# Optimization experiments

Measured on AMD Instinct MI355X. Metric: run time of the kernel, lower is better.

The kernel has to match this reference:

```python
import math
import jax
import jax.numpy as jnp
from jax import lax
import numpy as np

D_MODEL = 4096
BATCH = 2
SEQ = 8192
DEPTH = 2

EPS = 1e-6
SSD_W = 2048
SSD_HEAD_DIM = 64
SSD_HEADS = SSD_W // SSD_HEAD_DIM
SSD_GROUPS = 8
SSD_STATE = 128
SSD_CONV = 4
SSD_CHUNK = 128
SSD_CONV_DIM = SSD_W + 2 * SSD_GROUPS * SSD_STATE
SWA_W = 1024
SWA_HEAD_DIM = 64
SWA_HEADS = SWA_W // SWA_HEAD_DIM
SWA_KV_HEADS = 4
WINDOW = 128
REL_BUCKETS = 32
REL_MAX_DIST = 128
GLA_W = 1024
GLA_HEADS = 4
GLA_DV = GLA_W // GLA_HEADS
GLA_DK = GLA_DV // 2
GLA_K_TOT = GLA_HEADS * GLA_DK
GLA_RANK = 16
GLA_TAU = 16.0
GLA_CHUNK = 64
D_MIX = SSD_W + SWA_W + GLA_W
D_FF = 11008
FFN_CONV = 3
SPLIT_SIZES = (SSD_W, SSD_CONV_DIM, SSD_HEADS,
               SWA_W, SWA_KV_HEADS * SWA_HEAD_DIM, SWA_KV_HEADS * SWA_HEAD_DIM,
               GLA_K_TOT, GLA_K_TOT, GLA_W, GLA_W, GLA_RANK)
D_IN = sum(SPLIT_SIZES)


def rmsnorm(x, w):
    xf = x.astype(jnp.float32)
    y = xf * lax.rsqrt(jnp.mean(xf * xf, axis=-1, keepdims=True) + EPS)
    return (y * w.astype(jnp.float32)).astype(x.dtype)


def causal_dwconv(x, w, b):
    K = w.shape[0]
    S = x.shape[1]
    xp = jnp.pad(x, ((0, 0), (K - 1, 0), (0, 0)))
    y = b
    for i in range(K):
        y = y + xp[:, i:i + S] * w[i]
    return y


def t5_bucket(dist):
    max_exact = REL_BUCKETS // 2
    d = jnp.maximum(dist.astype(jnp.float32), 1.0)
    large = max_exact + (jnp.log(d / max_exact) / math.log(REL_MAX_DIST / max_exact)
                         * (REL_BUCKETS - max_exact)).astype(jnp.int32)
    large = jnp.minimum(large, REL_BUCKETS - 1)
    return jnp.where(dist < max_exact, dist, large)


def t5_window_bias(rel_bias):
    qi = jnp.arange(WINDOW)[:, None]
    kj = jnp.arange(2 * WINDOW)[None, :]
    dist = jnp.clip(qi + WINDOW - kj, 0, WINDOW - 1)
    b = rel_bias[t5_bucket(dist)]
    b = jnp.transpose(b, (2, 0, 1))
    return b.reshape(SWA_KV_HEADS, SWA_HEADS // SWA_KV_HEADS, WINDOW, 2 * WINDOW).astype(jnp.float32)


def ssd_chunked(x, dt, A, Bm, Cm):
    b, s, h, p = x.shape
    g, n = Bm.shape[2], Bm.shape[3]
    r = h // g
    L = SSD_CHUNK
    c = s // L
    xd = (x * dt[..., None]).reshape(b, c, L, g, r, p)
    a_cs = jnp.cumsum((dt * A).reshape(b, c, L, g, r), axis=2)
    Bc = Bm.reshape(b, c, L, g, n)
    Cc = Cm.reshape(b, c, L, g, n)
    tril = jnp.tril(jnp.ones((L, L), bool))
    seg = a_cs[:, :, :, None] - a_cs[:, :, None, :]
    decay = jnp.exp(jnp.where(tril[:, :, None, None], seg, -jnp.inf))
    cb = jnp.einsum('bclgn,bcsgn->bclsg', Cc, Bc)
    y_diag = jnp.einsum('bclsgr,bcsgrp->bclgrp', cb[..., None] * decay, xd)
    decay_to_end = jnp.exp(a_cs[:, :, -1:] - a_cs)
    states = jnp.einsum('bcsgn,bcsgrp->bcgrpn', Bc, xd * decay_to_end[..., None])
    chunk_decay = jnp.exp(a_cs[:, :, -1])

    def step(hs, inp):
        st, dec = inp
        return hs * dec[..., None, None] + st, hs

    h0 = jnp.zeros((b, g, r, p, n), jnp.float32)
    _, prev = lax.scan(step, h0, (jnp.moveaxis(states, 1, 0), jnp.moveaxis(chunk_decay, 1, 0)))
    prev = jnp.moveaxis(prev, 0, 1)
    y_off = jnp.einsum('bclgn,bcgrpn->bclgrp', Cc, prev) * jnp.exp(a_cs)[..., None]
    return (y_diag + y_off).reshape(b, s, h, p)


def ssd_mixer(z, xbc, dt_raw, conv_w, conv_b, dt_bias, a_log, d_skip, norm_w):
    Bsz, S, _ = z.shape
    f32 = jnp.float32
    xbc = jax.nn.silu(causal_dwconv(xbc, conv_w, conv_b))
    xs, Bm, Cm = jnp.split(xbc, [SSD_W, SSD_W + SSD_GROUPS * SSD_STATE], axis=-1)
    xs = xs.astype(f32).reshape(Bsz, S, SSD_HEADS, SSD_HEAD_DIM)
    Bm = Bm.astype(f32).reshape(Bsz, S, SSD_GROUPS, SSD_STATE)
    Cm = Cm.astype(f32).reshape(Bsz, S, SSD_GROUPS, SSD_STATE)
    dt = jax.nn.softplus(dt_raw.astype(f32) + dt_bias.astype(f32))
    A = -jnp.exp(a_log.astype(f32))
    y = ssd_chunked(xs, dt, A, Bm, Cm) + xs * d_skip.astype(f32)[:, None]
    y = y.reshape(Bsz, S, SSD_W) * jax.nn.silu(z.astype(f32))
    yg = y.reshape(Bsz, S, SSD_GROUPS, SSD_W // SSD_GROUPS)
    yg = yg * lax.rsqrt(jnp.mean(yg * yg, axis=-1, keepdims=True) + EPS)
    return (yg.reshape(Bsz, S, SSD_W) * norm_w.astype(f32)).astype(z.dtype)


def swa_mixer(q, k, v, sinks, bias, norm_w):
    Bsz, S, _ = q.shape
    W = WINDOW
    nb = S // W
    G = SWA_HEADS // SWA_KV_HEADS
    f32 = jnp.float32
    qb = q.reshape(Bsz, nb, W, SWA_KV_HEADS, G, SWA_HEAD_DIM)
    k = k.reshape(Bsz, S, SWA_KV_HEADS, SWA_HEAD_DIM)
    v = v.reshape(Bsz, S, SWA_KV_HEADS, SWA_HEAD_DIM)

    def band(t):
        prev = jnp.pad(t, ((0, 0), (W, 0), (0, 0), (0, 0)))[:, :S]
        shp = (Bsz, nb, W, SWA_KV_HEADS, SWA_HEAD_DIM)
        return jnp.concatenate([prev.reshape(shp), t.reshape(shp)], axis=2)

    kb, vb = band(k), band(v)
    s = jnp.einsum('bnqhgd,bnkhd->bnhgqk', qb, kb).astype(f32) * (SWA_HEAD_DIM ** -0.5) + bias
    qi = jnp.arange(W)[:, None]
    kj = jnp.arange(2 * W)[None, :]
    dist = qi + W - kj
    valid = (dist >= 0) & (dist < W)
    valid_blk = jnp.where((jnp.arange(nb) == 0)[:, None, None], valid & (kj >= W), valid)
    s = jnp.where(valid_blk[None, :, None, None], s, -jnp.inf)
    sk = sinks.astype(f32).reshape(SWA_KV_HEADS, G)[None, None, :, :, None, None]
    m = jnp.maximum(jnp.max(s, axis=-1, keepdims=True), sk)
    p = jnp.exp(s - m)
    p = p / (jnp.sum(p, axis=-1, keepdims=True) + jnp.exp(sk - m))
    o = jnp.einsum('bnhgqk,bnkhd->bnqhgd', p.astype(v.dtype), vb).reshape(Bsz, S, SWA_W)
    return rmsnorm(o, norm_w)


def gla_mixer(q, k, v, g_out, g_lr, w_gate, b_gate, norm_w):
    Bsz, S, _ = q.shape
    L = GLA_CHUNK
    c = S // L
    f32 = jnp.float32
    log_a = jax.nn.log_sigmoid(g_lr.astype(f32) @ w_gate.astype(f32) + b_gate.astype(f32)) / GLA_TAU
    shp_k = (Bsz, c, L, GLA_HEADS, GLA_DK)
    q = q.astype(f32).reshape(shp_k) * (GLA_DK ** -0.5)
    k = k.astype(f32).reshape(shp_k)
    v = v.astype(f32).reshape(Bsz, c, L, GLA_HEADS, GLA_DV)
    b_cum = jnp.cumsum(log_a.reshape(shp_k), axis=2)
    q_dec = q * jnp.exp(b_cum)
    k_inv = k * jnp.exp(-b_cum)
    causal = jnp.tril(jnp.ones((L, L), bool))
    att = jnp.where(causal, jnp.einsum('bclhk,bcshk->bchls', q_dec, k_inv), 0.0)
    o = jnp.einsum('bchls,bcshv->bclhv', att, v)
    k_end = k * jnp.exp(b_cum[:, :, -1:] - b_cum)
    states = jnp.einsum('bcshk,bcshv->bchkv', k_end, v)
    decay = jnp.exp(b_cum[:, :, -1])

    def step(st_c, inp):
        st, dec = inp
        return st_c * dec[..., None] + st, st_c

    s0 = jnp.zeros((Bsz, GLA_HEADS, GLA_DK, GLA_DV), f32)
    _, prev = lax.scan(step, s0, (jnp.moveaxis(states, 1, 0), jnp.moveaxis(decay, 1, 0)))
    prev = jnp.moveaxis(prev, 0, 1)
    o = o + jnp.einsum('bclhk,bchkv->bclhv', q_dec, prev)
    o = o.reshape(Bsz, S, GLA_HEADS, GLA_DV)
    o = o * lax.rsqrt(jnp.mean(o * o, axis=-1, keepdims=True) + EPS) * norm_w.astype(f32)
    o = o.reshape(Bsz, S, GLA_W) * jax.nn.silu(g_out.astype(f32))
    return o.astype(g_out.dtype)


def setup_inputs(seed: int = 0) -> dict:
    key = jax.random.key(seed)
    ks = jax.random.split(key, 24)
    f32 = jnp.float32
    Ld = DEPTH

    def nrm(k, shape, scale):
        return jax.random.normal(k, shape, f32) * scale

    def gain(k, shape):
        return 1.0 + 0.02 * jax.random.normal(k, shape, f32)

    dt0 = jnp.exp(jax.random.uniform(ks[5], (Ld, SSD_HEADS), f32, math.log(1e-3), math.log(1e-1)))
    dt_bias = dt0 + jnp.log(-jnp.expm1(-dt0))
    a_log = jnp.log(jax.random.uniform(ks[6], (Ld, SSD_HEADS), f32, 1.0, 16.0))
    return {
        "x": nrm(ks[0], (BATCH, SEQ, D_MODEL), 1.0),
        "attn_norm": gain(ks[1], (Ld, D_MODEL)),
        "w_in": nrm(ks[2], (Ld, D_MODEL, D_IN), D_MODEL ** -0.5),
        "ssd_conv_w": nrm(ks[3], (Ld, SSD_CONV, SSD_CONV_DIM), SSD_CONV ** -0.5),
        "ssd_conv_b": nrm(ks[4], (Ld, SSD_CONV_DIM), 0.02),
        "ssd_dt_bias": dt_bias,
        "ssd_a_log": a_log,
        "ssd_d": 1.0 + 0.1 * jax.random.normal(ks[7], (Ld, SSD_HEADS), f32),
        "ssd_norm": gain(ks[8], (Ld, SSD_W)),
        "swa_sinks": nrm(ks[9], (Ld, SWA_HEADS), 1.0),
        "swa_norm": gain(ks[10], (Ld, SWA_W)),
        "gla_w_gate": nrm(ks[11], (Ld, GLA_RANK, GLA_K_TOT), GLA_RANK ** -0.5),
        "gla_b_gate": nrm(ks[12], (Ld, GLA_K_TOT), 0.5),
        "gla_norm": gain(ks[13], (Ld, GLA_DV)),
        "w_out": nrm(ks[14], (Ld, D_MIX, D_MODEL), D_MIX ** -0.5),
        "ffn_norm": gain(ks[15], (Ld, D_MODEL)),
        "w_gate": nrm(ks[16], (Ld, D_MODEL, D_FF), D_MODEL ** -0.5),
        "w_up": nrm(ks[17], (Ld, D_MODEL, D_FF), D_MODEL ** -0.5),
        "ffn_conv_w": nrm(ks[18], (Ld, FFN_CONV, D_FF), FFN_CONV ** -0.5),
        "ffn_conv_b": nrm(ks[19], (Ld, D_FF), 0.02),
        "w_down": nrm(ks[20], (Ld, D_FF, D_MODEL), D_FF ** -0.5),
        "rel_bias": nrm(ks[21], (REL_BUCKETS, SWA_HEADS), 0.5),
        "final_norm": gain(ks[22], (D_MODEL,)),
    }


def reference(x, attn_norm, w_in, ssd_conv_w, ssd_conv_b, ssd_dt_bias, ssd_a_log, ssd_d, ssd_norm,
              swa_sinks, swa_norm, gla_w_gate, gla_b_gate, gla_norm, w_out, ffn_norm, w_gate, w_up,
              ffn_conv_w, ffn_conv_b, w_down, rel_bias, final_norm):
    bias = t5_window_bias(rel_bias)
    split_at = [int(i) for i in np.cumsum(SPLIT_SIZES)[:-1]]
    for l in range(DEPTH):
        h = rmsnorm(x, attn_norm[l])
        proj = h @ w_in[l]
        (z, xbc, dt_raw, sq, sk, sv, gq, gk, gv, gg, glr) = jnp.split(proj, split_at, axis=-1)
        y_a = ssd_mixer(z, xbc, dt_raw, ssd_conv_w[l], ssd_conv_b[l], ssd_dt_bias[l],
                        ssd_a_log[l], ssd_d[l], ssd_norm[l])
        y_b = swa_mixer(sq, sk, sv, swa_sinks[l], bias, swa_norm[l])
        y_c = gla_mixer(gq, gk, gv, gg, glr, gla_w_gate[l], gla_b_gate[l], gla_norm[l])
        x = x + jnp.concatenate([y_a, y_b, y_c], axis=-1) @ w_out[l]
        h = rmsnorm(x, ffn_norm[l])
        gate = causal_dwconv(h @ w_gate[l], ffn_conv_w[l], ffn_conv_b[l])
        x = x + (jax.nn.silu(gate) * (h @ w_up[l])) @ w_down[l]
    return rmsnorm(x, final_norm)
```

## Files before the change

### kernel.hip

```cpp
#include <hip/hip_runtime.h>
#include <cstdio>
#include <cstdint>
namespace pg8 {
#define PG8_LAS __attribute__((address_space(3)))
typedef unsigned short bf16_t;
typedef short bf16x8 __attribute__((ext_vector_type(8)));
typedef float f32x4 __attribute__((ext_vector_type(4)));
typedef unsigned u32x4 __attribute__((ext_vector_type(4)));
constexpr int BM = 256, BK = 64, HALF = 128, HTB = HALF * BK * 2  , STAGE_BYTES = 8 * HTB, NXCD = 8, WGM = 8;

__host__ __device__ __forceinline__ int lds_byte(int r, int c) { const int st = (r >> 4) * 2 + (c >> 5), rr = r & 15, cc = c & 31, ob = rr * 64 + cc * 2; return st * 1024 + (ob ^ (((ob >> 9) & 1) << 5)); }
__host__ __device__ __forceinline__ void stage_rc(int b, int& R, int& C) { const int st = b / 1024, sb = b % 1024, swz = sb ^ (((sb >> 9) & 1) << 5); R = (st >> 1) * 16 + swz / 64; C = (st & 1) * 32 + (swz % 64) / 2; }
__host__ __device__ __forceinline__ int perm32(int rho) { const int n = rho >> 4, i = rho & 15; return 8 * (i >> 2) + 4 * n + (i & 3); }

struct Unit { int pm, pn; };
struct Gemm { const bf16_t* A; const bf16_t* Bt; int M, N, K; };

struct StaticOrder {
    int nM, nN, nwg, G, c, wgm;
    __host__ __device__ void init(int M, int N, int G_, int c_, int wgm_ = WGM) { nM = M / BM; nN = N / BM; nwg = nM * nN; G = G_; c = c_; wgm = wgm_; }
    __host__ __device__ bool next(int i, Unit& u) const {
        const long L = (long)i * G + c; if (L >= nwg) return false;
        int wgid = (int)L; { const int q = nwg / NXCD, r = nwg % NXCD, xcd = wgid % NXCD, off = wgid / NXCD; wgid = (xcd < r ? xcd * (q + 1) : r * (q + 1) + (xcd - r) * q) + off; }
        const int nig = wgm * nN, gid = wgid / nig, fm = gid * wgm, gsz = (nM - fm) < wgm ? (nM - fm) : wgm;
// ... 316 lines not shown
#define LDS_WAIT() asm volatile("s_waitcnt lgkmcnt(0)" ::: "memory")
__device__ __forceinline__ unsigned f2bf(float f) { unsigned u = __builtin_bit_cast(unsigned, f); return (u + 0x7fffu + ((u >> 16) & 1u)) >> 16; }
__device__ __forceinline__ unsigned pk2(float lo, float hi) { return pg8::cvt_pk_bf16(lo, hi); }
__device__ __forceinline__ float bflo(unsigned w) { return __uint_as_float(w << 16); }
__device__ __forceinline__ float bfhi(unsigned w) { return __uint_as_float(w & 0xffff0000u); }
__device__ __forceinline__ float bf1(bf16 h) { return __uint_as_float((unsigned)h << 16); }
__device__ __forceinline__ float silu_f(float x) { return x * __builtin_amdgcn_rcpf(1.f + __expf(-x)); }
__device__ __forceinline__ float wave_sum(float v) {
#pragma unroll
    for (int o = 1; o < 64; o <<= 1) v += __shfl_xor(v, o);
    return v;
}
template <int CTRL> __device__ __forceinline__ float dpp_f(float v) { return __int_as_float(__builtin_amdgcn_update_dpp(0, __float_as_int(v), CTRL, 0xf, 0xf, false)); }
__device__ __forceinline__ float row16_sum(float v) { v += dpp_f<0xB1>(v); v += dpp_f<0x4E>(v); v += dpp_f<0x124>(v); v += dpp_f<0x128>(v); return v; }
__device__ __forceinline__ float pair_sum(float v) { return v + dpp_f<0xB1>(v); }
#define XB_TMO      128
#define XB_XCNT(j)  (256  + 64 * (j))
#define XB_XSUB(j)  (1280 + 64 * (j))
#define XB_XGEN(j)  (2304 + 64 * (j))
#define XB_TOP      3328
#define XB_TOPGEN   3392
#define XCD_BAR_WORDS 3456
#define XB_SPIN_CAP (1u << 18)

__device__ __forceinline__ unsigned xb_ld(unsigned* p)              { return __hip_atomic_load(p, __ATOMIC_RELAXED, __HIP_MEMORY_SCOPE_AGENT); }
__device__ __forceinline__ unsigned xb_add(unsigned* p, unsigned v) { return __hip_atomic_fetch_add(p, v, __ATOMIC_RELAXED, __HIP_MEMORY_SCOPE_AGENT); }
__device__ __forceinline__ unsigned xb_xcc_id() { return (unsigned)__builtin_amdgcn_s_getreg((3 << 11) | 20) & 0xFu; }
#define XB_SPIN(cond, bar) do { unsigned _sp = 0; while (cond) { __builtin_amdgcn_s_sleep(1); \
    if ((++_sp & 255u) == 0u) { if (xb_ld(&(bar)[XB_TMO])) break; if (_sp > XB_SPIN_CAP) { atomicAdd(&(bar)[XB_TMO], 1u); break; } } } } while (0)

struct XcdBarrier {
    unsigned* bar; unsigned x;
    volatile LAS unsigned* st;
};

__device__ __forceinline__ XcdBarrier xcd_barrier_post(unsigned* bar, volatile LAS unsigned* st) {
    XcdBarrier b; b.bar = bar; b.x = xb_xcc_id(); b.st = st;
    if (threadIdx.x == 0) (void)xb_add(&bar[XB_XCNT(b.x)], 1u);
    return b;
}
__device__ __forceinline__ void xcd_barrier_complete(unsigned* bar, unsigned x, unsigned& nloc, unsigned& nx) {
    const unsigned G = gridDim.x * gridDim.y * gridDim.z;
    unsigned sum, cnt, mine, sp = 0u;
    for (;;) {
        sum = 0u; cnt = 0u; mine = 0u;
#pragma unroll
        for (unsigned j = 0; j < 16; ++j) { const unsigned c = xb_ld(&bar[XB_XCNT(j)]); sum += c; cnt += (c > 0u) ? 1u : 0u; mine = (j == x) ? c : mine; }
        if (sum == G) break;
        __builtin_amdgcn_s_sleep(1);
        if ((++sp & 255u) == 0u) { if (xb_ld(&bar[XB_TMO])) break; if (sp > XB_SPIN_CAP) { atomicAdd(&bar[XB_TMO], 1u); break; } }
    }
    nloc = mine > 0u ? mine : 1u; nx = cnt > 0u ? cnt : 1u;
}

__device__ __forceinline__ void xcd_barrier(const XcdBarrier& b) {
    asm volatile("s_waitcnt vmcnt(0)" ::: "memory");
    __syncthreads();
    if (threadIdx.x == 0) {
        unsigned* bar = b.bar;
        __builtin_amdgcn_s_waitcnt(0);
        unsigned nloc = b.st[0], nx = b.st[1];
        if (nloc == 0u) { xcd_barrier_complete(bar, b.x, nloc, nx); b.st[0] = nloc; b.st[1] = nx; }
        const unsigned old = xb_add(&bar[XB_XSUB(b.x)], 1u);
        const unsigned gen = old / nloc;
        if (old + 1u == (gen + 1u) * nloc) {
            __builtin_amdgcn_fence(__ATOMIC_RELEASE, "agent");
            asm volatile("s_waitcnt vmcnt(0)" ::: "memory");
            const unsigned og = xb_add(&bar[XB_TOP], 1u);
            const unsigned tg = og / nx;
            if (og + 1u == (tg + 1u) * nx) xb_add(&bar[XB_TOPGEN], 1u);
            else XB_SPIN(xb_ld(&bar[XB_TOPGEN]) == tg, bar);
            __builtin_amdgcn_fence(__ATOMIC_ACQUIRE, "agent");
            xb_add(&bar[XB_XGEN(b.x)], 1u);
            asm volatile("s_waitcnt vmcnt(0)" ::: "memory");
        } else {
            XB_SPIN(xb_ld(&bar[XB_XGEN(b.x)]) == gen, bar);
            __builtin_amdgcn_fence(__ATOMIC_ACQUIRE, "agent");
            asm volatile("s_waitcnt vmcnt(0)" ::: "memory");
        }
    }
    __syncthreads();
}

struct Args { const float* in[N_IN]; float* out; unsigned char* ws; int ph_lo, ph_hi, li, pad; };
struct Ctx {
    LAS unsigned char* lds;
    int tid, lane, wave, G, bid;
    const float* const* in; float* out; unsigned char* ws;
};
__device__ const unsigned char T5_BUCKET[128] = {0, 1, 2, 3, 4, 5, 6, 7, 8, 9, 10, 11, 12, 13, 14, 15, 16, 16, 16, 17, 17, 18, 18, 18, 19, 19, 19, 20, 20, 20, 20, 21, 21, 21, 21, 22, 22, 22, 22, 22, 23, 23, 23, 23, 23, 23, 24, 24, 24, 24, 24, 24, 25, 25, 25, 25, 25, 25, 25, 26, 26, 26, 26, 26, 26, 26, 26, 27, 27, 27, 27, 27, 27, 27, 27, 27, 27, 28, 28, 28, 28, 28, 28, 28, 28, 28, 28, 29, 29, 29, 29, 29, 29, 29, 29, 29, 29, 29, 29, 30, 30, 30, 30, 30, 30, 30, 30, 30, 30, 30, 30, 30, 30, 31, 31, 31, 31, 31, 31, 31, 31, 31, 31, 31, 31, 31, 31, 31};

struct TItem { const float* src; bf16* dst; int N, K, nvalid; };
constexpr int CV_NITEMS = 32 * 86 * 3 + 32 * 32 + 86 * 32;
__device__ __forceinline__ TItem titem_decode(Ctx& C, int l, int it) {
    constexpr int I_IN = 32 * 86, I_OUT = 32 * 32, I_G = 32 * 86;
    TItem t; int r = it, kb, nb;
    if (r < I_IN) { kb = r / 86; nb = r % 86; t.N = DIN; t.K = DM; t.src = C.in[I_W_IN] + (size_t)l * DM * DIN; t.dst = (bf16*)(C.ws + WS_WIN) + (size_t)(128 * nb) * DM; }
    else if ((r -= I_IN) < I_OUT) { kb = r / 32; nb = r % 32; t.N = DM; t.K = DM; t.src = C.in[I_W_OUT] + (size_t)l * DM * DM; t.dst = (bf16*)(C.ws + WS_WOUT) + (size_t)(128 * nb) * DM; }
    else if ((r -= I_OUT) < I_G) { kb = r / 86; nb = r % 86; t.N = DFF; t.K = DM; t.src = C.in[I_W_GATE] + (size_t)l * DM * DFF; t.dst = (bf16*)(C.ws + WS_WGU) + (size_t)(256 * nb) * DM; }
    else if ((r -= I_G) < I_G) { kb = r / 86; nb = r % 86; t.N = DFF; t.K = DM; t.src = C.in[I_W_UP] + (size_t)l * DM * DFF; t.dst = (bf16*)(C.ws + WS_WGU) + (size_t)(256 * nb + 128) * DM; }
    else { r -= I_G; kb = r / 32; nb = r % 32; t.N = DM; t.K = DFF; t.src = C.in[I_W_DOWN] + (size_t)l * DFF * DM; t.dst = (bf16*)(C.ws + WS_WDN) + (size_t)(128 * nb) * DFF; }
    t.src += (size_t)(128 * kb) * t.N + 128 * nb; t.dst += 128 * kb;
    const int rem = t.N - 128 * nb; t.nvalid = rem >= 128 ? 128 : (rem > 0 ? rem : 0);
    return t;
}
__device__ __forceinline__ void titem_load(const TItem& t, f32x4 (&v)[8], int wave, int lane) {
    const bool nv = 4 * (lane & 31) < t.nvalid; const float* p = t.src + (size_t)(16 * wave + 2 * (lane >> 5)) * t.N + 4 * (lane & 31);
#pragma unroll
    for (int i = 0; i < 4; ++i) { v[2 * i] = nv ? *(const GAS f32x4*)(p + (size_t)(4 * i) * t.N) : (f32x4){0.f, 0.f, 0.f, 0.f}; v[2 * i + 1] = nv ? *(const GAS f32x4*)(p + (size_t)(4 * i + 1) * t.N) : (f32x4){0.f, 0.f, 0.f, 0.f}; }
}
__device__ __forceinline__ void titem_store(const TItem& t, const f32x4 (&v)[8], LAS unsigned* T, int tid, int wave, int lane) {
    __syncthreads();
    { const int kd = 8 * wave + (lane >> 5);
#pragma unroll
      for (int i = 0; i < 4; ++i)
#pragma unroll
          for (int e = 0; e < 4; ++e) T[(4 * (lane & 31) + e) * 65 + ((kd + 2 * i) ^ ((lane & 31) >> 3))] = pg8::cvt_pk_bf16(v[2 * i][e], v[2 * i + 1][e]); }
    __syncthreads();
    const int ch = tid & 15;
#pragma unroll
    for (int ps = 0; ps < 4; ++ps) { const int n = 32 * ps + (tid >> 4); const LAS unsigned* s = T + n * 65 + 4 * ch;
        v4u o; o.x = s[0 ^ ps]; o.y = s[1 ^ ps]; o.z = s[2 ^ ps]; o.w = s[3 ^ ps];
        *(GAS v4u*)(t.dst + (size_t)n * t.K + 8 * ch) = o; }
}
__device__ __forceinline__ void convert_weights(Ctx& C, int l, int lo, int hi) {
    LAS unsigned* T = (LAS unsigned*)C.lds;
    int it = lo + C.bid;
    if (it < hi) {
        TItem cur = titem_decode(C, l, it); f32x4 va[8], vb[8];
        titem_load(cur, va, C.wave, C.lane);
        for (;;) {
            int nx = it + C.G; TItem tn = cur; const bool hn = nx < hi;
            if (hn) { tn = titem_decode(C, l, nx); titem_load(tn, vb, C.wave, C.lane); }
            titem_store(cur, va, T, C.tid, C.wave, C.lane);
            if (!hn) break;
            nx += C.G; const bool hn2 = nx < hi; TItem t2 = tn;
            if (hn2) { t2 = titem_decode(C, l, nx); titem_load(t2, va, C.wave, C.lane); }
            titem_store(tn, vb, T, C.tid, C.wave, C.lane);
            if (!hn2) break;
            cur = t2; it = nx;
        }
    }
    __syncthreads();
}
constexpr int CV_DN_LO = CV_NITEMS - 86 * 32, CV_UP_LO = CV_DN_LO - 32 * 86, CV_A_ITEMS = CV_UP_LO;
__device__ __forceinline__ float row_ssq(const f32x4 (&v)[16]) { float ss = 0.f;
#pragma unroll
    for (int j = 0; j < 16; ++j) ss += (v[j].x * v[j].x + v[j].y * v[j].y) + (v[j].z * v[j].z + v[j].w * v[j].w);
    return ss; }
__device__ __forceinline__ void rmsnorm_phase(Ctx& C, const float* X, const float* w, bf16* H) {
    const int gw = C.bid * NWAVES + C.wave, NGW = C.G * NWAVES, lane = C.lane;
    const GAS f32x4* wr = (const GAS f32x4*)w + lane;
    for (int m = gw; m < M; m += 2 * NGW) {
        const int m2 = m + NGW; const bool h2 = m2 < M;
        const GAS f32x4* x0 = (const GAS f32x4*)(X + (size_t)m * DM) + lane; const GAS f32x4* x1 = (const GAS f32x4*)(X + (size_t)(h2 ? m2 : m) * DM) + lane;
        f32x4 v0[16], v1[16];
#pragma unroll
        for (int j = 0; j < 16; ++j) v0[j] = x0[64 * j];
#pragma unroll
        for (int j = 0; j < 16; ++j) v1[j] = x1[64 * j];
        const float r0 = 1.f / sqrtf(wave_sum(row_ssq(v0)) * (1.f / DM) + EPS), r1 = 1.f / sqrtf(wave_sum(row_ssq(v1)) * (1.f / DM) + EPS);
        GAS v2u* o0 = (GAS v2u*)(H + (size_t)m * DM) + lane; GAS v2u* o1 = (GAS v2u*)(H + (size_t)m2 * DM) + lane;
#pragma unroll
        for (int j = 0; j < 16; ++j) { const f32x4 g = wr[64 * j]; v2u o; o.x = pk2(v0[j].x * r0 * g.x, v0[j].y * r0 * g.y); o.y = pk2(v0[j].z * r0 * g.z, v0[j].w * r0 * g.w); o0[64 * j] = o;
            if (h2) { v2u p; p.x = pk2(v1[j].x * r1 * g.x, v1[j].y * r1 * g.y); p.y = pk2(v1[j].z * r1 * g.z, v1[j].w * r1 * g.w); o1[64 * j] = p; } }
    }
}
__device__ __forceinline__ float row_ssq8(const v4u (&v)[8]) { float ss = 0.f;
#pragma unroll
    for (int j = 0; j < 8; ++j) { const float a0 = bflo(v[j].x), a1 = bfhi(v[j].x), a2 = bflo(v[j].y), a3 = bfhi(v[j].y), a4 = bflo(v[j].z), a5 = bfhi(v[j].z), a6 = bflo(v[j].w), a7 = bfhi(v[j].w);
        ss += ((a0 * a0 + a1 * a1) + (a2 * a2 + a3 * a3)) + ((a4 * a4 + a5 * a5) + (a6 * a6 + a7 * a7)); }
    return ss; }
__device__ __forceinline__ void rmsnorm_phase_b(Ctx& C, const bf16* X, const float* w, bf16* H) {
    const int gw = C.bid * NWAVES + C.wave, NGW = C.G * NWAVES, lane = C.lane;
    for (int m = gw; m < M; m += 2 * NGW) {
        const int m2 = m + NGW; const bool h2 = m2 < M;
        const GAS v4u* x0 = (const GAS v4u*)(X + (size_t)m * DM) + lane; const GAS v4u* x1 = (const GAS v4u*)(X + (size_t)(h2 ? m2 : m) * DM) + lane;
        v4u v0[8], v1[8];
#pragma unroll
        for (int j = 0; j < 8; ++j) v0[j] = x0[64 * j];
#pragma unroll
        for (int j = 0; j < 8; ++j) v1[j] = x1[64 * j];
        const float r0 = 1.f / sqrtf(wave_sum(row_ssq8(v0)) * (1.f / DM) + EPS), r1 = 1.f / sqrtf(wave_sum(row_ssq8(v1)) * (1.f / DM) + EPS);
        GAS v4u* o0 = (GAS v4u*)(H + (size_t)m * DM) + lane; GAS v4u* o1 = (GAS v4u*)(H + (size_t)m2 * DM) + lane;
#pragma unroll
        for (int j = 0; j < 8; ++j) { const f32x4 g0 = *(const GAS f32x4*)(w + 512 * j + 8 * lane), g1 = *(const GAS f32x4*)(w + 512 * j + 8 * lane + 4);
            { const v4u x = v0[j]; v4u o; o.x = pk2(bflo(x.x) * r0 * g0.x, bfhi(x.x) * r0 * g0.y); o.y = pk2(bflo(x.y) * r0 * g0.z, bfhi(x.y) * r0 * g0.w); o.z = pk2(bflo(x.z) * r0 * g1.x, bfhi(x.z) * r0 * g1.y); o.w = pk2(bflo(x.w) * r0 * g1.z, bfhi(x.w) * r0 * g1.w); o0[64 * j] = o; }
            if (h2) { const v4u x = v1[j]; v4u o; o.x = pk2(bflo(x.x) * r1 * g0.x, bfhi(x.x) * r1 * g0.y); o.y = pk2(bflo(x.y) * r1 * g0.z, bfhi(x.y) * r1 * g0.w); o.z = pk2(bflo(x.z) * r1 * g1.x, bfhi(x.z) * r1 * g1.y); o.w = pk2(bflo(x.w) * r1 * g1.z, bfhi(x.w) * r1 * g1.w); o1[64 * j] = o; } }
    }
}
__device__ __forceinline__ void final_norm_phase(Ctx& C, const bf16* X, const float* w, float* OUT) {
    const int gw = C.bid * NWAVES + C.wave, NGW = C.G * NWAVES, lane = C.lane;
    for (int m = gw; m < M; m += 2 * NGW) {
        const int m2 = m + NGW; const bool h2 = m2 < M;
        const GAS v4u* x0 = (const GAS v4u*)(X + (size_t)m * DM) + lane; const GAS v4u* x1 = (const GAS v4u*)(X + (size_t)(h2 ? m2 : m) * DM) + lane;
        v4u v0[8], v1[8];
#pragma unroll
        for (int j = 0; j < 8; ++j) v0[j] = x0[64 * j];
#pragma unroll
        for (int j = 0; j < 8; ++j) v1[j] = x1[64 * j];
        const float r0 = 1.f / sqrtf(wave_sum(row_ssq8(v0)) * (1.f / DM) + EPS), r1 = 1.f / sqrtf(wave_sum(row_ssq8(v1)) * (1.f / DM) + EPS);
        float* o0 = OUT + (size_t)m * DM + 8 * lane; float* o1 = OUT + (size_t)m2 * DM + 8 * lane;
#pragma unroll
        for (int j = 0; j < 8; ++j) { const f32x4 g0 = *(const GAS f32x4*)(w + 512 * j + 8 * lane), g1 = *(const GAS f32x4*)(w + 512 * j + 8 * lane + 4);
            { const v4u x = v0[j]; *(GAS f32x4*)(o0 + 512 * j) = (f32x4){bflo(x.x) * r0 * g0.x, bfhi(x.x) * r0 * g0.y, bflo(x.y) * r0 * g0.z, bfhi(x.y) * r0 * g0.w}; *(GAS f32x4*)(o0 + 512 * j + 4) = (f32x4){bflo(x.z) * r0 * g1.x, bfhi(x.z) * r0 * g1.y, bflo(x.w) * r0 * g1.z, bfhi(x.w) * r0 * g1.w}; }
            if (h2) { const v4u x = v1[j]; *(GAS f32x4*)(o1 + 512 * j) = (f32x4){bflo(x.x) * r1 * g0.x, bfhi(x.x) * r1 * g0.y, bflo(x.y) * r1 * g0.z, bfhi(x.y) * r1 * g0.w}; *(GAS f32x4*)(o1 + 512 * j + 4) = (f32x4){bflo(x.z) * r1 * g1.x, bfhi(x.z) * r1 * g1.y, bflo(x.w) * r1 * g1.z, bfhi(x.w) * r1 * g1.w}; } }
    }
}

typedef short bf16x8 __attribute__((ext_vector_type(8)));
typedef short s16x4 __attribute__((ext_vector_type(4)));
__device__ __forceinline__ f32x4 mfma16(bf16x8 a, bf16x8 b, f32x4 c) { return __builtin_amdgcn_mfma_f32_16x16x32_bf16(a, b, c, 0, 0, 0); }
__device__ __forceinline__ bf16x8 pack8(f32x4 lo, f32x4 hi) { v4u w; w.x = pg8::cvt_pk_bf16(lo.x, lo.y); w.y = pg8::cvt_pk_bf16(lo.z, lo.w); w.z = pg8::cvt_pk_bf16(hi.x, hi.y); w.w = pg8::cvt_pk_bf16(hi.z, hi.w); return __builtin_bit_cast(bf16x8, w); }
__device__ __forceinline__ bf16x8 gfrag(const bf16* Mx, size_t ld, int row0, int k0, int lane) { return *(const GAS bf16x8*)(Mx + (size_t)(row0 + (lane & 15)) * ld + k0 + 8 * (lane >> 4)); }
__device__ __forceinline__ bf16x8 trfrag(const LAS unsigned char* img, int stride, int r0, int r1, int col0, int lane) {
    const int q = (lane & 15) >> 2, p = lane & 3;
    const s16x4 a = __builtin_amdgcn_ds_read_tr16_b64_v4i16((LAS s16x4*)(img + (r0 + q) * stride + (col0 + 4 * p) * 2));
    const s16x4 b = __builtin_amdgcn_ds_read_tr16_b64_v4i16((LAS s16x4*)(img + (r1 + q) * stride + (col0 + 4 * p) * 2));
    return __builtin_shufflevector(a, b, 0, 1, 2, 3, 4, 5, 6, 7);
}
__device__ __forceinline__ float xsum4(float v) { v += __shfl_xor(v, 16); v += __shfl_xor(v, 32); return v; }
__device__ __forceinline__ float xmax4(float v) { v = fmaxf(v, __shfl_xor(v, 16)); v = fmaxf(v, __shfl_xor(v, 32)); return v; }

constexpr int SWA_QSTRIDE = 528;
constexpr int SWA_VSTRIDE = 144;
constexpr int SWA_V_BYTES = 192 * SWA_VSTRIDE;
__device__ __forceinline__ void swa_unit_mfma(Ctx& C, int l, int unit) {
    const int b = unit >> 7, qb = unit & 127, q0 = qb * 64;
    const int tid = C.tid, lane = C.lane, w = C.wave, c = lane & 15, hq = lane >> 4;
    LAS unsigned char* Vimg = C.lds;
    LAS unsigned char* Kimg = C.lds + 30720;
    LAS float* tb = (LAS float*)(C.lds + 61440);
    LAS float* ssqx = (LAS float*)(C.lds + 61440 + 12288);
    LAS unsigned char* Qimg = C.lds + 75776;
    const bf16* PROJ = (const bf16*)(C.ws + WS_PROJ); bf16* OSWA = (bf16*)(C.ws + WS_OSWA); bf16* Y = (bf16*)(C.ws + WS_Y);
    const bf16* Pb = PROJ + (size_t)b * SEQ * DINP;
    __syncthreads();
    for (int i = tid; i < 16 * 192; i += NTHR) { const int hd = i / 192, x = i % 192, dist = x - 32; tb[i] = (dist >= 0 && dist < 128) ? C.in[I_REL_BIAS][T5_BUCKET[dist] * SWA_H + hd] : 0.f; }
    if (tid < 16 * 9) { *(LAS v4u*)(Vimg + (192 + tid / 9) * SWA_VSTRIDE + 16 * (tid % 9)) = (v4u){0u, 0u, 0u, 0u}; *(LAS v4u*)(Kimg + (192 + tid / 9) * SWA_VSTRIDE + 16 * (tid % 9)) = (v4u){0u, 0u, 0u, 0u}; }
    const int g = w >> 1, qhalf = w & 1;
    float ssq0 = 0.f, ssq1 = 0.f;
    for (int kvh = 0; kvh < 4; ++kvh) {
        const int head = kvh * 4 + g;
        __syncthreads();
        { v4u tv[3], tk[3], tq[4];
#pragma unroll
          for (int it = 0; it < 4; ++it) { const int idx = tid + NTHR * it, t = idx >> 5, cg = idx & 31; tq[it] = __builtin_nontemporal_load((const GAS v4u*)(Pb + (size_t)(q0 + t) * DINP + C_SQ + kvh * 256 + 8 * cg)); }
#pragma unroll
// ... 442 lines not shown
                for (int t2 = 0; t2 < 2; ++t2) { const int s0 = 32 * ks2 + 16 * t2 + 4 * hq; const f32x4 as4 = *(const LAS f32x4*)(acs + hh * 128 + s0), dt4 = *(const LAS f32x4*)(dts + hh * 128 + s0);
#pragma unroll
                    for (int r = 0; r < 4; ++r) { const float d = fminf(acs_l - as4[r], 0.f); lm[t2][r] = (s0 + r <= tl) ? cb[2 * ks2 + t2][r] * __expf(d) * dt4[r] : 0.f; } }
                const bf16x8 pf = pack8(lm[0], lm[1]);
#pragma unroll
                for (int pt = 0; pt < 4; ++pt) ya[pt] = mfma16(trfrag(Ximg, XI_STRIDE, 32 * ks2 + 4 * hq, 32 * ks2 + 16 + 4 * hq, hh * 64 + 16 * pt, lane), pf, ya[pt]);
            }
        }
        const float Dh = C.in[I_SSD_D][l * SSD_H + 4 * g + hh];
#pragma unroll
        for (int pt = 0; pt < 4; ++pt) { const int col = hh * 64 + 16 * pt + 4 * hq; const v2u xw = *(const LAS v2u*)(Ximg + tl * XI_STRIDE + col * 2); const v2u z2 = zz[pt];
            f32x4 v; v.x = (ya[pt].x + Dh * bflo(xw.x)) * silu_f(bflo(z2.x)); v.y = (ya[pt].y + Dh * bfhi(xw.x)) * silu_f(bfhi(z2.x)); v.z = (ya[pt].z + Dh * bflo(xw.y)) * silu_f(bflo(z2.y)); v.w = (ya[pt].w + Dh * bfhi(xw.y)) * silu_f(bfhi(z2.y));
            { v2u pk; pk.x = pk2(v.x, v.y); pk.y = pk2(v.z, v.w); yk[hh][pt] = pk; } ssq += (v.x * v.x + v.y * v.y) + (v.z * v.z + v.w * v.w); }
    }
    ssq = xsum4(ssq);
    const float rstd = 1.f / sqrtf(ssq * (1.f / 256.f) + EPS);
    const float* ssd_norm = C.in[I_SSD_NORM] + (size_t)l * SSD_W + g * 256;
#pragma unroll
    for (int hh = 0; hh < 4; ++hh)
#pragma unroll
        for (int pt = 0; pt < 4; ++pt) { const int col = hh * 64 + 16 * pt + 4 * hq; const f32x4 gn = *(const GAS f32x4*)(ssd_norm + col); const f32x4 v = (f32x4){bflo(yk[hh][pt].x), bfhi(yk[hh][pt].x), bflo(yk[hh][pt].y), bfhi(yk[hh][pt].y)};
            v2u ow; ow.x = pk2(v.x * rstd * gn.x, v.y * rstd * gn.y); ow.y = pk2(v.z * rstd * gn.z, v.w * rstd * gn.w); *(GAS v2u*)(Y + row * DM + g * 256 + col) = ow; }
}

__device__ __forceinline__ void mix_c1_phase(Ctx& C, int l) {
    const bool swa_first = ((C.bid >> 3) & 1) != 0;
#pragma nounroll
    for (int pass = 0; pass < 2; ++pass) {
        if ((pass == 0) == swa_first) {
            for (int u = C.bid; u < N_SWA_UNITS; u += C.G) { int t_ = threadIdx.x; asm volatile("" : "+v"(t_)); C.tid = t_; C.lane = t_ & 63; swa_unit_mfma(C, l, u); }
        } else {
            { int u = C.bid; SsdC1Pre p; if (u < N_SSD_CU) ssd_c1_load(C, u, p);
              while (u < N_SSD_CU) { { int t_ = threadIdx.x; asm volatile("" : "+v"(t_)); C.tid = t_; C.lane = t_ & 63; } __syncthreads(); ssd_c1_stage(C, p); __syncthreads(); const int un = u + C.G; if (un < N_SSD_CU) ssd_c1_load(C, un, p); ssd_c1_compute(C, u); u = un; } }
            { int u = C.bid; GlaC1Pre p; if (u < N_GLA_CU) gla_c1_load(C, u, p);
              while (u < N_GLA_CU) { { int t_ = threadIdx.x; asm volatile("" : "+v"(t_)); C.tid = t_; C.lane = t_ & 63; } __syncthreads(); gla_c1_stage(C, p); __syncthreads(); const int un = u + C.G; if (un < N_GLA_CU) gla_c1_load(C, un, p); gla_c1_compute(C, u); u = un; } }
        }
        { int t_ = threadIdx.x; asm volatile("" : "+v"(t_)); C.tid = t_; C.lane = t_ & 63; } __syncthreads();
    }
}
__device__ __forceinline__ void mix_c3_phase(Ctx& C, int l) {
    for (int u = C.bid; u < N_SSD_CU; u += C.G) { int t_ = threadIdx.x; asm volatile("" : "+v"(t_)); C.tid = t_; C.lane = t_ & 63; ssd_c3_unit(C, l, u); }
    for (int u = C.bid; u < N_GLA_CU; u += C.G) { int t_ = threadIdx.x; asm volatile("" : "+v"(t_)); C.tid = t_; C.lane = t_ & 63; gla_c3_unit(C, l, u); }
}

__device__ __forceinline__ void act_fixup_phase(Ctx& C, int l) {
    bf16* ACT = (bf16*)(C.ws + WS_ACT); const float* HTG = (const float*)(C.ws + WS_HTG); const float* HTU = (const float*)(C.ws + WS_HTU); const float* HBG = (const float*)(C.ws + WS_HBG);
    const float* cw = C.in[I_FFN_CONV_W] + (size_t)l * 3 * DFF; const float* cb = C.in[I_FFN_CONV_B] + (size_t)l * DFF;
    constexpr int NC4 = DFF / 4, NIT = (M / 64) * 2 * NC4;
    for (int it = C.bid * NTHR + C.tid; it < NIT; it += C.G * NTHR) {
        const int c4 = it % NC4, ri = it / NC4, i = ri & 1, blk = ri >> 1, c0 = 4 * c4; const bool first = (blk % (SEQ / 64)) == 0;
        const f32x4 z4 = (f32x4){0.f, 0.f, 0.f, 0.f};
        const f32x4 g0 = *(const GAS f32x4*)(HTG + ((size_t)blk * 2 + i) * DFF + c0), up = *(const GAS f32x4*)(HTU + ((size_t)blk * 2 + i) * DFF + c0);
        const f32x4 pb1 = first ? z4 : *(const GAS f32x4*)(HBG + ((size_t)(blk - 1) * 2 + 1) * DFF + c0), pb0 = first ? z4 : *(const GAS f32x4*)(HBG + ((size_t)(blk - 1) * 2 + 0) * DFF + c0);
        const f32x4 g1 = i ? *(const GAS f32x4*)(HTG + ((size_t)blk * 2 + 0) * DFF + c0) : pb1, g2 = i ? pb1 : pb0;
        const f32x4 w0 = *(const GAS f32x4*)(cw + c0), w1 = *(const GAS f32x4*)(cw + DFF + c0), w2 = *(const GAS f32x4*)(cw + 2 * DFF + c0), bb = *(const GAS f32x4*)(cb + c0);
        f32x4 o;
#pragma unroll
        for (int e = 0; e < 4; ++e) { const float gc = bb[e] + w0[e] * g2[e] + w1[e] * g1[e] + w2[e] * g0[e]; o[e] = silu_f(gc) * up[e]; }
        v2u ow; ow.x = pk2(o.x, o.y); ow.y = pk2(o.z, o.w); *(GAS v2u*)(ACT + (size_t)(64 * blk + i) * DFF + c0) = ow;
    }
}

constexpr int PH_PER_LAYER = 11, PH_FINAL = DEPTH * PH_PER_LAYER, N_PHASES = PH_FINAL + 1;
#ifndef WGM_DOWN
#define WGM_DOWN 4
#endif
#ifndef MK_ONE_LAUNCH
#define MK_ONE_LAUNCH 1
#endif
__global__ void __launch_bounds__(NTHR, 2) fwd_kernel(Args args) {
    extern __shared__ __attribute__((aligned(16))) unsigned char lds[];
    Ctx C;
    C.lds = (LAS unsigned char*)lds;
    C.tid = threadIdx.x; C.lane = C.tid & 63; C.wave = __builtin_amdgcn_readfirstlane(C.tid >> 6);
    C.G = gridDim.x; C.bid = blockIdx.x;
    C.in = args.in; C.out = args.out; C.ws = args.ws;
    volatile LAS unsigned* MISC = (volatile LAS unsigned*)(C.lds + MISC_OFF);
    for (int u = C.tid; u < (LDS_BYTES - MISC_OFF) / 4; u += NTHR) ((LAS unsigned*)(C.lds + MISC_OFF))[u] = 0u;
    __syncthreads();
    gu32* ctl = (gu32*)(args.ws + WS_CTL);
    XcdBarrier bar = xcd_barrier_post((unsigned*)(ctl + CW_BAR) + args.li * XCD_BAR_WORDS, MISC + 8);
    const int lo = args.ph_lo, hi = args.ph_hi;
#define IN(k) (lo <= (k) && (k) < hi)
#define SEAM(k) do { if (IN(k) && IN((k) + 1)) xcd_barrier(bar); } while (0)
    bf16* xb = (bf16*)(args.ws + WS_XB);
    bf16* H = (bf16*)(args.ws + WS_H);
#define LAUNDER() do { int t_ = threadIdx.x; asm volatile("" : "+v"(t_)); C.tid = t_; C.lane = t_ & 63; } while (0)
#define LAYER_BODY(l) do { \
        const int pb = l * PH_PER_LAYER; \
        LAUNDER(); \
        if (IN(pb + 0)) { convert_weights(C, l, 0, CV_A_ITEMS); if (l == 0) rmsnorm_phase(C, args.in[I_X], args.in[I_ATTN_NORM] + (size_t)l * DM, H); else rmsnorm_phase_b(C, xb, args.in[I_ATTN_NORM] + (size_t)l * DM, H); } \
        SEAM(pb + 0); \
        LAUNDER(); \
        if (IN(pb + 1)) { \
            pg8::Gemm g{H, (const bf16*)(args.ws + WS_WIN), M, DINP, DM}; pg8::StaticOrder S; S.init(M, DINP, C.G, C.bid); \
            pg8::EpiProjConv E{(bf16*)(args.ws + WS_PROJ), DINP, (bf16*)(args.ws + WS_XBC), args.in[I_SSD_CONV_W] + (size_t)l * 4 * SSD_CD, args.in[I_SSD_CONV_B] + (size_t)l * SSD_CD, (float*)(args.ws + WS_XHT), (float*)(args.ws + WS_XHB)}; \
            pg8::gemm_phase<pg8::EpiProjConv, pg8::StaticOrder, true, true>(C.lds, g, S, E); \
        } \
        SEAM(pb + 1); \
        LAUNDER(); \
        if (IN(pb + 2)) {   \
            const bool cvf = ((C.bid >> 3) & 1) != 0; \
            _Pragma("nounroll") for (int pass = 0; pass < 2; ++pass) { if ((pass == 0) == cvf) convert_weights(C, l, CV_UP_LO, CV_DN_LO); else prep_phase(C, l); LAUNDER(); __syncthreads(); } } \
        SEAM(pb + 2); \
        LAUNDER(); \
        if (IN(pb + 3)) mix_c1_phase(C, l); \
        SEAM(pb + 3); \
        LAUNDER(); \
        if (IN(pb + 4)) scan_phase(C); \
        SEAM(pb + 4); \
        LAUNDER(); \
        if (IN(pb + 5)) mix_c3_phase(C, l); \
        SEAM(pb + 5); \
        LAUNDER(); \
        if (IN(pb + 6)) { \
            pg8::Gemm g{(const bf16*)(args.ws + WS_Y), (const bf16*)(args.ws + WS_WOUT), M, DM, DM}; pg8::StaticOrder S; S.init(M, DM, C.G, C.bid); \
            if constexpr ((l) == 0) { pg8::EpiResB<true> E{(const void*)args.in[I_X], xb, DM}; pg8::gemm_phase<pg8::EpiResB<true>, pg8::StaticOrder, true, true>(C.lds, g, S, E); } \
            else { pg8::EpiResB<false> E{(const void*)xb, xb, DM}; pg8::gemm_phase<pg8::EpiResB<false>, pg8::StaticOrder, true, true>(C.lds, g, S, E); } \
        } \
        SEAM(pb + 6); \
        LAUNDER(); \
        if (IN(pb + 7)) rmsnorm_phase_b(C, xb, args.in[I_FFN_NORM] + (size_t)l * DM, H); \
        SEAM(pb + 7); \
        LAUNDER(); \
        if (IN(pb + 8)) { \
            pg8::Gemm g{H, (const bf16*)(args.ws + WS_WGU), M, DGU, DM}; pg8::StaticOrder S; S.init(M, DGU, C.G, C.bid); \
            pg8::EpiGateUp E{(bf16*)(args.ws + WS_ACT), args.in[I_FFN_CONV_W] + (size_t)l * 3 * DFF, args.in[I_FFN_CONV_B] + (size_t)l * DFF, (float*)(args.ws + WS_HTG), (float*)(args.ws + WS_HTU), (float*)(args.ws + WS_HBG), DFF}; \
            pg8::gemm_phase<pg8::EpiGateUp, pg8::StaticOrder, true, true>(C.lds, g, S, E); \
        } \
        SEAM(pb + 8); \
        LAUNDER(); \
        if (IN(pb + 9)) { const bool cvf = ((C.bid >> 3) & 1) != 0; \
            _Pragma("nounroll") for (int pass = 0; pass < 2; ++pass) { if ((pass == 0) == cvf) convert_weights(C, l, CV_DN_LO, CV_NITEMS); else act_fixup_phase(C, l); LAUNDER(); __syncthreads(); } } \
        SEAM(pb + 9); \
        LAUNDER(); \
        if (IN(pb + 10)) { \
            pg8::Gemm g{(const bf16*)(args.ws + WS_ACT), (const bf16*)(args.ws + WS_WDN), M, DM, DFF}; pg8::StaticOrder S; S.init(M, DM, C.G, C.bid, WGM_DOWN); \
            pg8::EpiResB<false> E{(const void*)xb, xb, DM}; \
            pg8::gemm_phase<pg8::EpiResB<false>, pg8::StaticOrder, true, true>(C.lds, g, S, E); \
        } \
        SEAM(pb + 10); \
     \
    } while (0)
    LAYER_BODY(0);
    LAYER_BODY(1);
#undef LAYER_BODY
    LAUNDER();
    if (IN(PH_FINAL)) final_norm_phase(C, xb, args.in[I_FINAL_NORM], args.out);
#undef IN
#undef SEAM
}

extern "C" void kernel_launch(void* const* d_in, const int* in_sizes, int n_in, void* d_out, int out_size, void* d_ws, size_t ws_size, hipStream_t stream) {
    static int grid = 0;
    if (grid == 0) {
        if (n_in != N_IN || out_size != M * DM || ws_size < WS_END) { fprintf(stderr, "kernel_launch: unexpected shapes (n_in %d, out %d, ws %zu < %zu)\n", n_in, out_size, ws_size, (size_t)WS_END); grid = -1; return; }
        int dev = 0, cus = 0, per_cu = 0;
        if (hipGetDevice(&dev) != hipSuccess || hipDeviceGetAttribute(&cus, hipDeviceAttributeMultiprocessorCount, dev) != hipSuccess) { grid = -1; return; }
        if (hipFuncSetAttribute((const void*)fwd_kernel, hipFuncAttributeMaxDynamicSharedMemorySize, LDS_BYTES) != hipSuccess) { fprintf(stderr, "kernel_launch: hipFuncSetAttribute failed\n"); grid = -1; return; }
        if (hipOccupancyMaxActiveBlocksPerMultiprocessor(&per_cu, (const void*)fwd_kernel, NTHR, LDS_BYTES) != hipSuccess || per_cu < 1) { fprintf(stderr, "kernel_launch: occupancy query says %d\n", per_cu); (void)hipGetLastError(); grid = -1; return; }
        grid = cus;
    }
    if (grid < 0) return;
    constexpr size_t kZero = (size_t)(CW_BAR + (MK_ONE_LAUNCH ? 1 : N_PHASES) * XCD_BAR_WORDS) * sizeof(unsigned);
    static_assert(kZero <= CTL_BYTES, "control region");
    if (hipMemsetAsync((char*)d_ws + WS_CTL, 0, kZero, stream) != hipSuccess) return;
    Args a{};
    for (int i = 0; i < N_IN; ++i) a.in[i] = (const float*)d_in[i];
    a.out = (float*)d_out; a.ws = (unsigned char*)d_ws; a.pad = 0;
#if MK_ONE_LAUNCH
    a.ph_lo = 0; a.ph_hi = N_PHASES; a.li = 0;
    hipLaunchKernelGGL(fwd_kernel, dim3(grid), dim3(NTHR), LDS_BYTES, stream, a);
#else
    for (int p = 0; p < N_PHASES; ++p) { a.ph_lo = p; a.ph_hi = p + 1; a.li = p;
        hipLaunchKernelGGL(fwd_kernel, dim3(grid), dim3(NTHR), LDS_BYTES, stream, a); }
#endif
}
```

Baseline: 11.31 ms.

## Split grid barriers to overlap layer-1 weight conversion with barrier waits

Splits the cross-XCD barrier into arrive and wait halves. In the fully fused launch, each seam between phases 2 and 17 now converts a 256-item slice of layer-1 weights while waiting, and the layer-1 phase-0 conversion skips those slices. The layer-0 rmsnorm also writes a bf16 copy of x so the first out-projection residual can use the bf16 path like layer 1. This hides conversion work behind barrier latency, at the cost of extra work per block at each seam and a bf16 rounding of the layer-0 residual input.

```diff
diff --git a/kernel.hip b/kernel.hip
--- a/kernel.hip
+++ b/kernel.hip
@@ -422,6 +422,45 @@
     __syncthreads();
 }
 
+__device__ __forceinline__ void xcd_barrier_arrive(const XcdBarrier& b) {
+    asm volatile("s_waitcnt vmcnt(0)" ::: "memory");
+    __syncthreads();
+    if (threadIdx.x == 0) {
+        unsigned* bar = b.bar;
+        __builtin_amdgcn_s_waitcnt(0);
+        unsigned nloc = b.st[0], nx = b.st[1];
+        if (nloc == 0u) { xcd_barrier_complete(bar, b.x, nloc, nx); b.st[0] = nloc; b.st[1] = nx; }
+        const unsigned old = xb_add(&bar[XB_XSUB(b.x)], 1u);
+        const unsigned gen = old / nloc;
+        unsigned role = 0u, tg = 0u;
+        if (old + 1u == (gen + 1u) * nloc) {
+            __builtin_amdgcn_fence(__ATOMIC_RELEASE, "agent");
+            asm volatile("s_waitcnt vmcnt(0)" ::: "memory");
+            const unsigned og = xb_add(&bar[XB_TOP], 1u);
+            tg = og / nx;
+            if (og + 1u == (tg + 1u) * nx) { xb_add(&bar[XB_TOPGEN], 1u); role = 2u; } else role = 1u;
+        }
+        b.st[2] = gen; b.st[3] = role; b.st[4] = tg;
+    }
+}
+__device__ __forceinline__ void xcd_barrier_wait(const XcdBarrier& b) {
+    if (threadIdx.x == 0) {
+        unsigned* bar = b.bar;
+        const unsigned gen = b.st[2], role = b.st[3], tg = b.st[4];
+        if (role != 0u) {
+            if (role == 1u) XB_SPIN(xb_ld(&bar[XB_TOPGEN]) == tg, bar);
+            __builtin_amdgcn_fence(__ATOMIC_ACQUIRE, "agent");
+            xb_add(&bar[XB_XGEN(b.x)], 1u);
+            asm volatile("s_waitcnt vmcnt(0)" ::: "memory");
+        } else {
+            XB_SPIN(xb_ld(&bar[XB_XGEN(b.x)]) == gen, bar);
+            __builtin_amdgcn_fence(__ATOMIC_ACQUIRE, "agent");
+            asm volatile("s_waitcnt vmcnt(0)" ::: "memory");
+        }
+    }
+    __syncthreads();
+}
+
 struct Args { const float* in[N_IN]; float* out; unsigned char* ws; int ph_lo, ph_hi, li, pad; };
 struct Ctx {
     LAS unsigned char* lds;
@@ -484,11 +523,12 @@
     __syncthreads();
 }
 constexpr int CV_DN_LO = CV_NITEMS - 86 * 32, CV_UP_LO = CV_DN_LO - 32 * 86, CV_A_ITEMS = CV_UP_LO;
+constexpr int SEAM_A1 = 9 * 256  , SEAM_B0 = 32 * 86  , SEAM_B1 = SEAM_B0 + 7 * 256  ;
 __device__ __forceinline__ float row_ssq(const f32x4 (&v)[16]) { float ss = 0.f;
 #pragma unroll
     for (int j = 0; j < 16; ++j) ss += (v[j].x * v[j].x + v[j].y * v[j].y) + (v[j].z * v[j].z + v[j].w * v[j].w);
     return ss; }
-__device__ __forceinline__ void rmsnorm_phase(Ctx& C, const float* X, const float* w, bf16* H) {
+__device__ __forceinline__ void rmsnorm_phase(Ctx& C, const float* X, const float* w, bf16* H, bf16* XB) {
     const int gw = C.bid * NWAVES + C.wave, NGW = C.G * NWAVES, lane = C.lane;
     const GAS f32x4* wr = (const GAS f32x4*)w + lane;
     for (int m = gw; m < M; m += 2 * NGW) {
@@ -504,6 +544,9 @@
 #pragma unroll
         for (int j = 0; j < 16; ++j) { const f32x4 g = wr[64 * j]; v2u o; o.x = pk2(v0[j].x * r0 * g.x, v0[j].y * r0 * g.y); o.y = pk2(v0[j].z * r0 * g.z, v0[j].w * r0 * g.w); o0[64 * j] = o;
             if (h2) { v2u p; p.x = pk2(v1[j].x * r1 * g.x, v1[j].y * r1 * g.y); p.y = pk2(v1[j].z * r1 * g.z, v1[j].w * r1 * g.w); o1[64 * j] = p; } }
+        GAS v2u* b0 = (GAS v2u*)(XB + (size_t)m * DM) + lane; GAS v2u* b1 = (GAS v2u*)(XB + (size_t)m2 * DM) + lane;
+#pragma unroll
+        for (int j = 0; j < 16; ++j) { v2u o; o.x = pk2(v0[j].x, v0[j].y); o.y = pk2(v0[j].z, v0[j].w); b0[64 * j] = o; if (h2) { v2u p; p.x = pk2(v1[j].x, v1[j].y); p.y = pk2(v1[j].z, v1[j].w); b1[64 * j] = p; } }
     }
 }
 __device__ __forceinline__ float row_ssq8(const v4u (&v)[8]) { float ss = 0.f;
@@ -1112,14 +1155,18 @@
     XcdBarrier bar = xcd_barrier_post((unsigned*)(ctl + CW_BAR) + args.li * XCD_BAR_WORDS, MISC + 8);
     const int lo = args.ph_lo, hi = args.ph_hi;
 #define IN(k) (lo <= (k) && (k) < hi)
-#define SEAM(k) do { if (IN(k) && IN((k) + 1)) xcd_barrier(bar); } while (0)
+    const bool seamfill = (lo == 0 && hi == N_PHASES);
+#define SEAM_LO(k) ((k) <= 10 ? ((k) - 2) * 256 : SEAM_B0 + ((k) - 11) * 256)
+#define SEAM(k) do { if (IN(k) && IN((k) + 1)) { \
+        if (seamfill && (k) >= 2 && (k) <= 17) { xcd_barrier_arrive(bar); LAUNDER(); convert_weights(C, 1, SEAM_LO(k), SEAM_LO(k) + 256); xcd_barrier_wait(bar); } \
+        else xcd_barrier(bar); } } while (0)
     bf16* xb = (bf16*)(args.ws + WS_XB);
     bf16* H = (bf16*)(args.ws + WS_H);
 #define LAUNDER() do { int t_ = threadIdx.x; asm volatile("" : "+v"(t_)); C.tid = t_; C.lane = t_ & 63; } while (0)
 #define LAYER_BODY(l) do { \
         const int pb = l * PH_PER_LAYER; \
         LAUNDER(); \
-        if (IN(pb + 0)) { convert_weights(C, l, 0, CV_A_ITEMS); if (l == 0) rmsnorm_phase(C, args.in[I_X], args.in[I_ATTN_NORM] + (size_t)l * DM, H); else rmsnorm_phase_b(C, xb, args.in[I_ATTN_NORM] + (size_t)l * DM, H); } \
+        if (IN(pb + 0)) { if (l == 1 && seamfill) { convert_weights(C, l, SEAM_A1, SEAM_B0); LAUNDER(); convert_weights(C, l, SEAM_B1, CV_A_ITEMS); } else convert_weights(C, l, 0, CV_A_ITEMS); LAUNDER(); if (l == 0) rmsnorm_phase(C, args.in[I_X], args.in[I_ATTN_NORM] + (size_t)l * DM, H, xb); else rmsnorm_phase_b(C, xb, args.in[I_ATTN_NORM] + (size_t)l * DM, H); } \
         SEAM(pb + 0); \
         LAUNDER(); \
         if (IN(pb + 1)) { \
@@ -1145,8 +1192,8 @@
         LAUNDER(); \
         if (IN(pb + 6)) { \
             pg8::Gemm g{(const bf16*)(args.ws + WS_Y), (const bf16*)(args.ws + WS_WOUT), M, DM, DM}; pg8::StaticOrder S; S.init(M, DM, C.G, C.bid); \
-            if constexpr ((l) == 0) { pg8::EpiResB<true> E{(const void*)args.in[I_X], xb, DM}; pg8::gemm_phase<pg8::EpiResB<true>, pg8::StaticOrder, true, true>(C.lds, g, S, E); } \
-            else { pg8::EpiResB<false> E{(const void*)xb, xb, DM}; pg8::gemm_phase<pg8::EpiResB<false>, pg8::StaticOrder, true, true>(C.lds, g, S, E); } \
+            pg8::EpiResB<false> E{(const void*)xb, xb, DM}; \
+            pg8::gemm_phase<pg8::EpiResB<false>, pg8::StaticOrder, true, true>(C.lds, g, S, E); \
         } \
         SEAM(pb + 6); \
         LAUNDER(); \
```

After: 11.27 ms, median of 2. About the same (-0.3%).
